# Performance work log

Hardware: AMD Instinct MI355X
Metric: run time of the kernel (lower is better)

The kernel has to match this reference:

```python
import math
import jax
import jax.numpy as jnp
from jax import lax

D_MODEL = 1024
BATCH = 8
SEQ = 4096
DEPTH = 2

HEAD_DIM = 64
ATTN_WIDTH = 3 * D_MODEL // 8
ATTN_HEADS = ATTN_WIDTH // HEAD_DIM
ATTN_GROUPS = ((128, 1), (512, 4), (2048, 16))
ATTN_HEADS_PER_GROUP = ATTN_HEADS // len(ATTN_GROUPS)
RWKV_WIDTH = 3 * D_MODEL // 8
RWKV_HEADS = RWKV_WIDTH // HEAD_DIM
DECAY_LORA = 64
AAA_LORA = 64
GATE_LORA = 128
RWKV_IN = 3 * RWKV_WIDTH + DECAY_LORA + AAA_LORA + GATE_LORA
RWKV_SPLITS = (RWKV_WIDTH, 2 * RWKV_WIDTH, 3 * RWKV_WIDTH,
               3 * RWKV_WIDTH + DECAY_LORA, 3 * RWKV_WIDTH + DECAY_LORA + AAA_LORA)
GN_EPS = 64e-5
SSM_WIDTH = D_MODEL // 4
SSM_GROUP_CH = 16
SSM_GROUPS = SSM_WIDTH // SSM_GROUP_CH
SSM_STATE = 64
STEP_MIN = 1e-3
STEP_MAX = 1e-1
N_BRANCH = 3
ATTN_IN = 3 * ATTN_WIDTH
RWKV_OFF = ATTN_IN
SSM_OFF = RWKV_OFF + RWKV_IN
GATE_OFF = SSM_OFF + SSM_WIDTH
N_IN = GATE_OFF + N_BRANCH * D_MODEL
FFN_HIDDEN = ((8 * D_MODEL + 3 * 256 - 1) // (3 * 256)) * 256
NORM_EPS = 1e-6


def rmsnorm(z, gain):
    zf = z.astype(jnp.float32)
    y = zf * lax.rsqrt(jnp.mean(zf * zf, axis=-1, keepdims=True) + NORM_EPS) * gain.astype(jnp.float32)
    return y.astype(z.dtype)


def token_shift(z):
    return jnp.pad(z, ((0, 0), (1, 0), (0, 0)))[:, :-1]


def dilated_window_attention(q, k, v, window, dilation):
    bsz, s, h, e = q.shape
    n_back = window // dilation
    span = n_back * dilation
    s_pad = -(-s // span) * span
    nb = s_pad // span

    def blocks(z):
        z = jnp.pad(z, ((0, 0), (0, s_pad - s), (0, 0), (0, 0)))
        return z.reshape(bsz, nb, n_back, dilation, h, e)

    def with_prev(z):
        prev = jnp.pad(z, ((0, 0), (1, 0), (0, 0), (0, 0), (0, 0), (0, 0)))[:, :-1]
        return jnp.concatenate([prev, z], axis=2)

    qb = blocks(q).astype(jnp.float32)
    kb = with_prev(blocks(k)).astype(jnp.float32)
    vb = with_prev(blocks(v)).astype(jnp.float32)
    scores = jnp.einsum('bnqrhe,bnkrhe->bnrhqk', qb, kb) * (e ** -0.5)
    qi = jnp.arange(n_back)[:, None]
    kj = jnp.arange(2 * n_back)[None, :]
    band = (kj >= qi) & (kj <= qi + n_back)
    has_prev = (jnp.arange(nb) > 0)[:, None, None] | (jnp.arange(2 * n_back) >= n_back)[None, None, :]
    mask = band[None] & has_prev
    scores = jnp.where(mask[None, :, None, None], scores, -jnp.inf)
    mx = jnp.max(scores, axis=-1, keepdims=True)
    p = jnp.exp(scores - mx)
    den = jnp.sum(p, axis=-1, keepdims=True)
    out = jnp.einsum('bnrhqk,bnkrhe->bnqrhe', p / den, vb)
    lse = (mx + jnp.log(den))[..., 0]
    out = out.reshape(bsz, s_pad, h, e)[:, :s]
    lse = jnp.transpose(lse, (0, 1, 4, 2, 3)).reshape(bsz, s_pad, h)[:, :s]
    return out, lse


def dilated_mixture_attention(p_attn):
    bsz, s, _ = p_attn.shape
    q, k, v = (t.reshape(bsz, s, ATTN_HEADS, HEAD_DIM) for t in jnp.split(p_attn, 3, axis=-1))
    outs, lses = [], []
    for g, (window, dilation) in enumerate(ATTN_GROUPS):
        hs = slice(g * ATTN_HEADS_PER_GROUP, (g + 1) * ATTN_HEADS_PER_GROUP)
        o, lse = dilated_window_attention(q[:, :, hs], k[:, :, hs], v[:, :, hs], window, dilation)
        outs.append(o)
        lses.append(lse)
    alpha = jax.nn.softmax(jnp.stack(lses, axis=0), axis=0)
    o = jnp.concatenate([o_g * alpha[g][..., None] for g, o_g in enumerate(outs)], axis=2)
    return o.reshape(bsz, s, ATTN_WIDTH)


def wkv7_scan(r, w, k, v, a, b):
    bsz, _, h, e = r.shape

    def step(state, inp):
        r_t, w_t, k_t, v_t, a_t, b_t = inp
        sa = jnp.einsum('bhij,bhj->bhi', state, a_t)
        state = (state * w_t[:, :, None, :] + sa[..., None] * b_t[:, :, None, :]
                 + v_t[..., None] * k_t[:, :, None, :])
        return state, jnp.einsum('bhij,bhj->bhi', state, r_t)

    xs = tuple(jnp.moveaxis(t, 1, 0) for t in (r, w, k, v, a, b))
    _, y = lax.scan(step, jnp.zeros((bsz, h, e, e), jnp.float32), xs)
    return jnp.moveaxis(y, 0, 1)


def rwkv7_time_mix(p_rwkv, shift_mix, w0, w2, a0, a2, g2, k_k, k_a, r_k, ln_w, ln_b):
    bsz, s, _ = p_rwkv.shape
    z = p_rwkv.astype(jnp.float32)
    z = z + (token_shift(z) - z) * shift_mix
    r, k, v, xw, xa, xg = jnp.split(z, RWKV_SPLITS, axis=-1)
    w = -jax.nn.softplus(-(w0 + jnp.tanh(xw) @ w2)) - 0.5
    decay = jnp.exp(-jnp.exp(w))
    a = jax.nn.sigmoid(a0 + xa @ a2)
    g = jax.nn.sigmoid(xg) @ g2

    def heads(t):
        return t.reshape(bsz, s, RWKV_HEADS, HEAD_DIM)

    kk = heads(k * k_k)
    kk = kk / jnp.maximum(jnp.linalg.norm(kk, axis=-1, keepdims=True), 1e-12)
    k = k * (1.0 + (a - 1.0) * k_a)
    r_h, k_h, v_h, a_h = heads(r), heads(k), heads(v), heads(a)
    y = wkv7_scan(r_h, heads(decay), k_h, v_h, -kk, kk * a_h)
    mu = jnp.mean(y, axis=-1, keepdims=True)
    var = jnp.mean(jnp.square(y - mu), axis=-1, keepdims=True)
    y = ((y - mu) * lax.rsqrt(var + GN_EPS)).reshape(bsz, s, RWKV_WIDTH) * ln_w + ln_b
    bonus = jnp.sum(r_h * k_h * r_k, axis=-1, keepdims=True) * v_h
    return (y + bonus.reshape(bsz, s, RWKV_WIDTH)) * g


def _complex_linear_combine(e1, e2):
    a1r, a1i, b1r, b1i = e1
    a2r, a2i, b2r, b2i = e2
    return (a2r * a1r - a2i * a1i, a2r * a1i + a2i * a1r,
            a2r * b1r - a2i * b1i + b2r, a2r * b1i + a2i * b1r + b2i)


def s5_glu(p_ssm, a_re, a_im, log_step, b_re, b_im, c_re, c_im, d_skip, w_val, w_gate):
    bsz, s, _ = p_ssm.shape
    u = p_ssm.astype(jnp.float32).reshape(bsz, s, SSM_GROUPS, SSM_GROUP_CH)
    lam_re = a_re.astype(jnp.float32)
    lam_im = a_im.astype(jnp.float32)
    step = jnp.exp(log_step.astype(jnp.float32))[:, None]
    mag = jnp.exp(lam_re * step)
    ang = lam_im * step
    abar_re, abar_im = mag * jnp.cos(ang), mag * jnp.sin(ang)
    inv = 1.0 / (lam_re * lam_re + lam_im * lam_im)
    f_re = ((abar_re - 1.0) * lam_re + abar_im * lam_im) * inv
    f_im = (abar_im * lam_re - (abar_re - 1.0) * lam_im) * inv
    bbar_re = f_re[..., None] * b_re - f_im[..., None] * b_im
    bbar_im = f_re[..., None] * b_im + f_im[..., None] * b_re
    bu_re = jnp.einsum('bsgc,gpc->bsgp', u, bbar_re)
    bu_im = jnp.einsum('bsgc,gpc->bsgp', u, bbar_im)
    shape = bu_re.shape
    _, _, x_re, x_im = lax.associative_scan(
        _complex_linear_combine,
        (jnp.broadcast_to(abar_re, shape), jnp.broadcast_to(abar_im, shape), bu_re, bu_im),
        axis=1)
    y = (jnp.einsum('bsgp,gcp->bsgc', x_re, c_re) - jnp.einsum('bsgp,gcp->bsgc', x_im, c_im)
         + d_skip.reshape(SSM_GROUPS, SSM_GROUP_CH) * u)
    zg = jax.nn.gelu(y.reshape(bsz, s, SSM_WIDTH))
    return (zg @ w_val) * jax.nn.sigmoid(zg @ w_gate)


def swiglu(u, w_gate_up, w_down):
    a, b = jnp.split(u @ w_gate_up, 2, axis=-1)
    return (jax.nn.silu(a) * b) @ w_down


def setup_inputs(seed: int = 0) -> dict:
    key = jax.random.key(seed)
    ks = iter(jax.random.split(key, 40))
    f32 = jnp.float32

    def nrm(shape, scale):
        return jax.random.normal(next(ks), shape, f32) * scale

    def uni(shape, lo, hi):
        return jax.random.uniform(next(ks), shape, f32, lo, hi)

    L, D = DEPTH, D_MODEL
    G, P, C = SSM_GROUPS, SSM_STATE, SSM_GROUP_CH
    return {
        "x": nrm((BATCH, SEQ, D), 1.0),
        "norm_mix": 1.0 + nrm((L, D), 0.02),
        "w_in": nrm((L, D, N_IN), D ** -0.5),
        "rwkv_shift_mix": uni((L, RWKV_IN), 0.0, 1.0),
        "rwkv_w0": uni((L, RWKV_WIDTH), -6.0, -1.0),
        "rwkv_w2": nrm((L, DECAY_LORA, RWKV_WIDTH), 0.1 * DECAY_LORA ** -0.5),
        "rwkv_a0": nrm((L, RWKV_WIDTH), 0.1),
        "rwkv_a2": nrm((L, AAA_LORA, RWKV_WIDTH), 0.5 * AAA_LORA ** -0.5),
        "rwkv_g2": nrm((L, GATE_LORA, RWKV_WIDTH), GATE_LORA ** -0.5),
        "rwkv_k_k": 0.85 + nrm((L, RWKV_WIDTH), 0.02),
        "rwkv_k_a": 1.0 + nrm((L, RWKV_WIDTH), 0.02),
        "rwkv_r_k": nrm((L, RWKV_HEADS, HEAD_DIM), 0.1),
        "rwkv_ln_w": 1.0 + nrm((L, RWKV_WIDTH), 0.02),
        "rwkv_ln_b": nrm((L, RWKV_WIDTH), 0.02),
        "ssm_a_re": -0.5 + nrm((L, G, P), 0.01),
        "ssm_a_im": jnp.pi * jnp.arange(P, dtype=f32) + nrm((L, G, P), 0.01),
        "ssm_log_step": uni((L, G), math.log(STEP_MIN), math.log(STEP_MAX)),
        "ssm_b_re": nrm((L, G, P, C), (2 * C) ** -0.5),
        "ssm_b_im": nrm((L, G, P, C), (2 * C) ** -0.5),
        "ssm_c_re": nrm((L, G, C, P), P ** -0.5),
        "ssm_c_im": nrm((L, G, C, P), P ** -0.5),
        "ssm_d": nrm((L, SSM_WIDTH), 1.0),
        "ssm_glu_val": nrm((L, SSM_WIDTH, SSM_WIDTH), SSM_WIDTH ** -0.5),
        "ssm_glu_gate": nrm((L, SSM_WIDTH, SSM_WIDTH), SSM_WIDTH ** -0.5),
        "w_branch_attn": nrm((L, ATTN_WIDTH, D), ATTN_WIDTH ** -0.5),
        "w_branch_rwkv": nrm((L, RWKV_WIDTH, D), RWKV_WIDTH ** -0.5),
        "w_branch_ssm": nrm((L, SSM_WIDTH, D), SSM_WIDTH ** -0.5),
        "w_out": nrm((L, D, D), D ** -0.5),
        "norm_ffn": 1.0 + nrm((L, D), 0.02),
        "ffn_w_gate_up": nrm((L, D, 2 * FFN_HIDDEN), D ** -0.5),
# ... rest of the reference not shown
```

## Files before the change

### kernel.hip

```cpp
#include <hip/hip_runtime.h>
#include <hip/hip_cooperative_groups.h>
#include <cstdio>
#include <cstdint>
namespace cg = cooperative_groups;
#ifndef ONE_LAUNCH
#define ONE_LAUNCH 1
#endif
namespace pg8 {
#define PG8_LAS __attribute__((address_space(3)))
typedef unsigned short bf16_t;
typedef short bf16x8 __attribute__((ext_vector_type(8)));
typedef float f32x4 __attribute__((ext_vector_type(4)));
typedef float f32x2 __attribute__((ext_vector_type(2)));
typedef unsigned u32x4 __attribute__((ext_vector_type(4)));
typedef unsigned u32x2 __attribute__((ext_vector_type(2)));
constexpr int BM = 256, BK = 64, HALF = 128, HTB = HALF * BK * 2  , STAGE_BYTES = 8 * HTB, NXCD = 8, WGM = 8;

__host__ __device__ __forceinline__ int lds_byte(int r, int c) { const int st = (r >> 4) * 2 + (c >> 5), rr = r & 15, cc = c & 31, ob = rr * 64 + cc * 2; return st * 1024 + (ob ^ (((ob >> 9) & 1) << 5)); }
__host__ __device__ __forceinline__ void stage_rc(int b, int& R, int& C) { const int st = b / 1024, sb = b % 1024, swz = sb ^ (((sb >> 9) & 1) << 5); R = (st >> 1) * 16 + swz / 64; C = (st & 1) * 32 + (swz % 64) / 2; }
__host__ __device__ __forceinline__ int perm32(int rho) { const int n = rho >> 4, i = rho & 15; return 8 * (i >> 2) + 4 * n + (i & 3); }

struct Unit { int pm, pn; };
constexpr size_t EP_XN = 68ull << 20, EP_PS = 132ull << 20, EP_GT = 308ull << 20, EP_SO = 404ull << 20, EP_BR = 421ull << 20;
struct Gemm { const bf16_t* A; const bf16_t* Bt; int N, K, lda; };

struct StaticOrder {
    static constexpr int nM = 128;
    int nN, G, c;
    __host__ __device__ void init(int N, int G_, int c_) { nN = N / BM; G = G_; c = c_; }
    __host__ __device__ bool next(int i, Unit& u) const {
        const int nwg = nM * nN;
        const long L = (long)i * G + c; if (L >= nwg) return false;
        int wgid = (int)L; { const int q = nwg / NXCD, r = nwg % NXCD, xcd = wgid % NXCD, off = wgid / NXCD; wgid = (xcd < r ? xcd * (q + 1) : r * (q + 1) + (xcd - r) * q) + off; }
        const int nig = WGM * nN, gid = wgid / nig, fm = gid * WGM, gsz = (nM - fm) < WGM ? (nM - fm) : WGM;
        u.pm = fm + ((wgid % nig) % gsz); u.pn = (wgid % nig) / gsz; return true;
    }
    __device__ __forceinline__ void a_ready(const Unit&) const {}
    __device__ __forceinline__ void done(const Unit&) const {}
};

__device__ __forceinline__ unsigned cvt_pk_bf16(float lo, float hi) { unsigned r; asm volatile("v_cvt_pk_bf16_f32 %0, %1, %2" : "=v"(r) : "v"(lo), "v"(hi)); return r; }
__device__ __forceinline__ float bf_lo(unsigned w) { return __uint_as_float(w << 16); }
__device__ __forceinline__ float bf_hi(unsigned w) { return __uint_as_float(w & 0xffff0000u); }
__device__ __forceinline__ float sigmoidf_(float x) { return __builtin_amdgcn_rcpf(1.0f + __expf(-x)); }


struct EpiAny;
__device__ __forceinline__ void epi_win(bf16_t* PS, unsigned char* GT, bf16_t* BRW, const f32x4 (&acc)[2][2][4][2], const Unit& u, int wr, int wc, int fr, int fq) {
        const int row0 = u.pm * BM + wr * 64 + fr;
        if (u.pn < 11) {
            const int col0 = u.pn * BM + wc * 32 + 8 * fq;
#pragma unroll
            for (int ai = 0; ai < 2; ++ai)
#pragma unroll
                for (int m = 0; m < 4; ++m) { bf16_t* rowp = PS + (size_t)(row0 + ai * HALF + m * 16) * 2816 + col0;
#pragma unroll
                    for (int bj = 0; bj < 2; ++bj) { const f32x4 v0 = acc[ai][bj][m][0], v1 = acc[ai][bj][m][1];
                        u32x4 w; w.x = cvt_pk_bf16(v0[0], v0[1]); w.y = cvt_pk_bf16(v0[2], v0[3]); w.z = cvt_pk_bf16(v1[0], v1[1]); w.w = cvt_pk_bf16(v1[2], v1[3]);
                        *(u32x4*)(rowp + bj * HALF) = w;
                        if (m == 3 && fr == 15) *(u32x4*)(BRW + (size_t)((row0 + ai * HALF + m * 16) >> 6) * 2816 + col0 + bj * HALF) = w; } }
        } else {
            const int col0 = (u.pn - 11) * BM + wc * 32 + 8 * fq;
#pragma unroll
            for (int ai = 0; ai < 2; ++ai)
#pragma unroll
                for (int m = 0; m < 4; ++m) { unsigned char* rowp = GT + (size_t)(row0 + ai * HALF + m * 16) * 3072 + col0;
#pragma unroll
                    for (int bj = 0; bj < 2; ++bj) { const f32x4 v0 = acc[ai][bj][m][0], v1 = acc[ai][bj][m][1];
                        unsigned q[8];
#pragma unroll
                        for (int k = 0; k < 4; ++k) { q[k] = (unsigned)(sigmoidf_(v0[k]) * 255.0f + 0.5f); q[4 + k] = (unsigned)(sigmoidf_(v1[k]) * 255.0f + 0.5f); }
                        u32x2 w; w.x = q[0] | (q[1] << 8) | (q[2] << 16) | (q[3] << 24); w.y = q[4] | (q[5] << 8) | (q[6] << 16) | (q[7] << 24);
                        *(u32x2*)(rowp + bj * HALF) = w; } }
        }
    }

__device__ __forceinline__ void epi_merge(bf16_t* MG, const unsigned char* GT, int gi, const f32x4 (&acc)[2][2][4][2], const Unit& u, int wr, int wc, int fr, int fq) {
        const int row0 = u.pm * BM + wr * 64 + fr, col0 = u.pn * BM + wc * 32 + 8 * fq;
#pragma unroll
        for (int ai = 0; ai < 2; ++ai)
#pragma unroll
            for (int m = 0; m < 4; ++m) { const size_t r = (size_t)(row0 + ai * HALF + m * 16);
#pragma unroll
                for (int bj = 0; bj < 2; ++bj) { const int c = col0 + bj * HALF;
                    const u32x2 gq = *(const u32x2*)(GT + r * 3072 + gi * 1024 + c);
                    float v[8];
#pragma unroll
                    for (int k = 0; k < 4; ++k) { v[k] = acc[ai][bj][m][0][k] * ((float)((gq.x >> (8 * k)) & 255u) * (1.0f / 255.0f)); v[4 + k] = acc[ai][bj][m][1][k] * ((float)((gq.y >> (8 * k)) & 255u) * (1.0f / 255.0f)); }
                    u32x4* dst = (u32x4*)(MG + r * 1024 + c);
                    if (gi > 0) { const u32x4 p = *dst;
                        v[0] += bf_lo(p.x); v[1] += bf_hi(p.x); v[2] += bf_lo(p.y); v[3] += bf_hi(p.y); v[4] += bf_lo(p.z); v[5] += bf_hi(p.z); v[6] += bf_lo(p.w); v[7] += bf_hi(p.w); }
                    u32x4 w; w.x = cvt_pk_bf16(v[0], v[1]); w.y = cvt_pk_bf16(v[2], v[3]); w.z = cvt_pk_bf16(v[4], v[5]); w.w = cvt_pk_bf16(v[6], v[7]);
                    *dst = w; } }
    }

__device__ __forceinline__ void epi_res(const float* base, float* out, const f32x4 (&acc)[2][2][4][2], const Unit& u, int wr, int wc, int fr, int fq) {
        const int row0 = u.pm * BM + wr * 64 + fr, col0 = u.pn * BM + wc * 32 + 4 * fq;
#pragma unroll
        for (int ai = 0; ai < 2; ++ai)
#pragma unroll
            for (int m = 0; m < 4; ++m) { const size_t off = (size_t)(row0 + ai * HALF + m * 16) * 1024 + col0;
#pragma unroll
                for (int bj = 0; bj < 2; ++bj)
#pragma unroll
                    for (int n = 0; n < 2; ++n) { const f32x4 b = *(const f32x4*)(base + off + bj * HALF + n * 16); *(f32x4*)(out + off + bj * HALF + n * 16) = b + acc[ai][bj][m][n]; } }
    }

template <int MODE> __device__ __forceinline__ void epi_pair(bf16_t* O, int ldo, const f32x4 (&acc)[2][2][4][2], const Unit& u, int wr, int wc, int fr, int fq) {
        const int row0 = u.pm * BM + wr * 64 + fr, col0 = u.pn * HALF + wc * 32 + 8 * fq;
#pragma unroll
        for (int ai = 0; ai < 2; ++ai)
#pragma unroll
            for (int m = 0; m < 4; ++m) { bf16_t* rowp = O + (size_t)(row0 + ai * HALF + m * 16) * ldo + col0;
                float v[8];
#pragma unroll
                for (int n = 0; n < 2; ++n)
#pragma unroll
                    for (int k = 0; k < 4; ++k) { const float a = acc[ai][0][m][n][k], b = acc[ai][1][m][n][k];
// ... 378 lines not shown
        const float lw = ln_w[hc], lb = ln_b[hc];
#pragma unroll
        for (int i = 0; i < 4; ++i) { const int t = F.wave + 8 * i; const int o = t * 64 + lane;
            const float y = YB[o]; const float mu = wave_sum(y) * (1.0f / 64.0f); const float dv = y - mu; const float var = wave_sum(dv * dv) * (1.0f / 64.0f);
            const float yn = dv * (1.0f / sqrtf(var + GN_EPS)) * lw + lb;
            const float out = (yn + BON[t] * ZV[o]) * GG[o];
            PS[(row0 + t) * PSW + C_RW + h * 64 + lane] = (bf16)f2bf(out); }
        __syncthreads();
    }
}

__device__ __forceinline__ float gelu_tanh(float x) { const float u = 0.7978845608028654f * (x + 0.044715f * x * x * x); const float th = 1.0f - 2.0f / (__expf(2.0f * u) + 1.0f); return 0.5f * x * (1.0f + th); }
__device__ __forceinline__ void ssm_v1(const KA& A, const Ctx& F, int l, int b, int g) {
    bf16* PS = (bf16*)(F.ws + WS_PS);
    float* L = (float*)F.lds;
    float* U = L, *XR = L + 1024, *XI = L + 1024 + 64 * 65, *CR = L + 1024 + 2 * 64 * 65, *CI = CR + 1024;
    const int tid = F.tid, lane = F.lane, p = lane;
    float are, aim, bre[16], bim[16];
    {
        const float step = __expf(A.in(16)[l * 16 + g]);
        const float lr = A.in(14)[(size_t)l * 1024 + g * 64 + p], li = A.in(15)[(size_t)l * 1024 + g * 64 + p];
        const float mag = __expf(lr * step), ang = li * step; float sn, cs; sincosf(ang, &sn, &cs);
        are = mag * cs; aim = mag * sn;
        const float inv = 1.0f / (lr * lr + li * li);
        const float fre = ((are - 1.0f) * lr + aim * li) * inv, fim = (aim * lr - (are - 1.0f) * li) * inv;
        const float* br = A.in(17) + (size_t)l * 16384 + (size_t)(g * 64 + p) * 16, *bi = A.in(18) + (size_t)l * 16384 + (size_t)(g * 64 + p) * 16;
#pragma unroll
        for (int c = 0; c < 16; ++c) { bre[c] = fre * br[c] - fim * bi[c]; bim[c] = fre * bi[c] + fim * br[c]; }
    }
    for (int e = tid; e < 1024; e += NTHREADS) { CR[e] = A.in(19)[(size_t)l * 16384 + g * 1024 + e]; CI[e] = A.in(20)[(size_t)l * 16384 + g * 1024 + e]; }
    const float* dsk = A.in(21) + l * 256 + g * 16;
    float xr = 0.f, xi = 0.f;
#pragma unroll 1
    for (int ch = 0; ch < SEQ / 64; ++ch) {
        const size_t row0 = (size_t)b * SEQ + ch * 64;
        for (int e = tid; e < 1024; e += NTHREADS) { const int t = e >> 4, c = e & 15; U[e] = bf2f(PS[(row0 + t) * PSW + C_SSM + g * 16 + c]); }
        __syncthreads();
#pragma unroll
        for (int i = 0; i < 8; ++i) { const int t = F.wave + 8 * i; float sr = 0.f, sii = 0.f;
#pragma unroll
            for (int c = 0; c < 16; ++c) { const float u = U[t * 16 + c]; sr += bre[c] * u; sii += bim[c] * u; }
            XR[t * 65 + p] = sr; XI[t * 65 + p] = sii; }
        __syncthreads();
        if (F.wave == 0) {
#pragma unroll 4
            for (int t = 0; t < 64; ++t) { const float nr = are * xr - aim * xi + XR[t * 65 + p], ni = are * xi + aim * xr + XI[t * 65 + p]; xr = nr; xi = ni; XR[t * 65 + p] = xr; XI[t * 65 + p] = xi; }
        }
        __syncthreads();
        { const int t = tid >> 3, c2 = (tid & 7) * 2;
#pragma unroll
          for (int q = 0; q < 2; ++q) { const int c = c2 + q; float y = 0.f;
#pragma unroll 4
              for (int pp = 0; pp < 64; ++pp) y += CR[c * 64 + pp] * XR[t * 65 + pp] - CI[c * 64 + pp] * XI[t * 65 + pp];
              y += dsk[c] * U[t * 16 + c];
              PS[(row0 + t) * PSW + C_SSM + g * 16 + c] = (bf16)f2bf(gelu_tanh(y)); } }
        __syncthreads();
    }
}
typedef short bf16x8_t __attribute__((ext_vector_type(8)));
typedef float f32x16 __attribute__((ext_vector_type(16)));
typedef short v4i16_t __attribute__((ext_vector_type(4)));
typedef __bf16 bf16x2_t __attribute__((ext_vector_type(2)));
typedef float f32x2_t __attribute__((ext_vector_type(2)));
__device__ __forceinline__ unsigned cvtpk(float lo, float hi) { f32x2_t v = {lo, hi}; bf16x2_t b = __builtin_convertvector(v, bf16x2_t); return __builtin_bit_cast(unsigned, b); }
__device__ __forceinline__ v4i16_t ds_tr16(const unsigned char* p) { return __builtin_amdgcn_ds_read_tr16_b64_v4i16((LAS v4i16_t*)p); }
__device__ __forceinline__ int crow16(int g, int hh) { return (g & 3) + 8 * (g >> 2) + 4 * hh; }

constexpr int ATT_VS = 96;
constexpr int ATT_ITEMS = BATCH * 6 * 16;

__device__ __forceinline__ void attn_v2(const KA& A, const Ctx& F, int l) {
    bf16* PS = (bf16*)(F.ws + WS_PS); float* LSE = (float*)(F.ws + WS_LSE);
    unsigned char* VI = F.lds;
    const int lane = F.lane, q = lane & 31, hh = lane >> 5, w = F.wave;
    unsigned* ctr = (unsigned*)(F.ws + WS_CTL) + CW_ATT + 64 * l + ((F.dry && (DRY_SEL & 2)) ? 32 : 0); volatile unsigned* slot = (volatile unsigned*)(F.lds + MISC_OFF + 64);
#pragma unroll 1
    for (;;) {
        if (F.tid == 0) *slot = __hip_atomic_fetch_add(ctr, 1u, __ATOMIC_RELAXED, __HIP_MEMORY_SCOPE_AGENT);
        __syncthreads();
        const int item = (int)*slot;
        if (item >= ATT_ITEMS) break;
        const int idx16 = item & 15, h = (item >> 4) % 6, b = item / 96;
        const int g = h >> 1, dsh = 2 * g, dil = 1 << dsh;
        const int bpr = 16 >> dsh, r = idx16 / bpr, i0 = (idx16 % bpr) * 256;
        const size_t tb = (size_t)b * SEQ + r;
#pragma unroll
        for (int ps = 0; ps < 6; ++ps) { const int row = (F.tid >> 3) + 64 * ps, ch = F.tid & 7; int ki = i0 - 128 + row; ki = ki < 0 ? 0 : ki;
            const v4u v = *(const v4u*)(PS + (tb + (size_t)ki * dil) * PSW + C_V + h * 64 + ch * 8);
            *(v4u*)(VI + (row * ATT_VS + ch * 8) * 2) = v; }
        bf16x8_t qf[4];
        { const bf16* qp = PS + (tb + (size_t)(i0 + 32 * w + q) * dil) * PSW + C_Q + h * 64 + 8 * hh;
#pragma unroll
          for (int s = 0; s < 4; ++s) qf[s] = *(const bf16x8_t*)(qp + 16 * s); }
        f32x16 p[5];
#pragma unroll
        for (int kt = 0; kt < 5; ++kt) {
            int ki = i0 + 32 * w - 128 + 32 * kt + q; ki = ki < 0 ? 0 : ki;
            const bf16* kp = PS + (tb + (size_t)ki * dil) * PSW + C_K + h * 64 + 8 * hh;
            bf16x8_t kf[4];
#pragma unroll
            for (int s = 0; s < 4; ++s) kf[s] = *(const bf16x8_t*)(kp + 16 * s);
            f32x16 acc = {};
#pragma unroll
            for (int s = 0; s < 4; ++s) acc = __builtin_amdgcn_mfma_f32_32x32x16_bf16(kf[s], qf[s], acc, 0, 0, 0);
            p[kt] = acc;
        }
        const int kbase = i0 + 32 * w - 128;
        float mx = -3.0e38f;
#pragma unroll
        for (int kt = 0; kt < 5; ++kt)
#pragma unroll
            for (int gq = 0; gq < 16; ++gq) { const int kl = crow16(gq, hh); const int dist = q + 128 - 32 * kt - kl;
                const bool ok = (dist >= 0) && (dist <= 128) && (kbase + 32 * kt + kl >= 0);
                const float s = ok ? p[kt][gq] : -3.0e38f; p[kt][gq] = s; mx = fmaxf(mx, s); }
        mx = xmax32(mx);
        const float sc = 0.125f * 1.4426950408889634f;
        float l = 0.f;
#pragma unroll
        for (int kt = 0; kt < 5; ++kt)
#pragma unroll
            for (int gq = 0; gq < 16; ++gq) { const float e = __builtin_amdgcn_exp2f((p[kt][gq] - mx) * sc); p[kt][gq] = e; l += e; }
        l = xsum32(l);
        __syncthreads();
        f32x16 o[2]; o[0] = f32x16{}; o[1] = f32x16{};
        const unsigned char* vb = VI + ((32 * w + 4 * hh + ((lane & 15) >> 2)) * ATT_VS + 16 * ((lane >> 4) & 1) + 4 * (lane & 3)) * 2;
#pragma unroll
        for (int kt = 0; kt < 5; ++kt)
#pragma unroll
            for (int s = 0; s < 2; ++s) {
                v4u pw; pw.x = cvtpk(p[kt][8 * s + 0], p[kt][8 * s + 1]); pw.y = cvtpk(p[kt][8 * s + 2], p[kt][8 * s + 3]); pw.z = cvtpk(p[kt][8 * s + 4], p[kt][8 * s + 5]); pw.w = cvtpk(p[kt][8 * s + 6], p[kt][8 * s + 7]);
                const bf16x8_t pb = __builtin_bit_cast(bf16x8_t, pw);
#pragma unroll
                for (int dt = 0; dt < 2; ++dt) {
                    const unsigned char* vp = vb + ((32 * kt + 16 * s) * ATT_VS + 32 * dt) * 2;
                    const v4i16_t lo = ds_tr16(vp), hi = ds_tr16(vp + 8 * ATT_VS * 2);
                    const bf16x8_t va = (bf16x8_t){lo[0], lo[1], lo[2], lo[3], hi[0], hi[1], hi[2], hi[3]};
                    o[dt] = __builtin_amdgcn_mfma_f32_32x32x16_bf16(va, pb, o[dt], 0, 0, 0);
                }
            }
        const float il = 1.0f / l;
        bf16* op = PS + (tb + (size_t)(i0 + 32 * w + q) * dil) * PSW + C_Q + h * 64 + 4 * hh;
#pragma unroll
        for (int dt = 0; dt < 2; ++dt)
#pragma unroll
            for (int g4 = 0; g4 < 4; ++g4) { v2u wv; wv.x = cvtpk(o[dt][4 * g4 + 0] * il, o[dt][4 * g4 + 1] * il); wv.y = cvtpk(o[dt][4 * g4 + 2] * il, o[dt][4 * g4 + 3] * il);
                if (!(F.dry && (DRY_SEL & 2))) *(v2u*)(op + 32 * dt + 8 * g4) = wv; }
        if (hh == 0 && !(F.dry && (DRY_SEL & 2))) LSE[(tb + (size_t)(i0 + 32 * w + q) * dil) * 6 + h] = mx * 0.125f + __logf(l);
        __syncthreads();
    }
}
constexpr int TS = 72;
constexpr int TILE = 64 * TS * 2;
constexpr int RL_A = 0 * TILE, RL_B = 1 * TILE, RL_K = 2 * TILE, RL_R = 3 * TILE, RL_V = 4 * TILE, RL_BH = 5 * TILE, RL_KH = 6 * TILE,
              RL_AK = 7 * TILE, RL_RB = 8 * TILE, RL_RK = 9 * TILE, RL_AABF = 10 * TILE, RL_E1 = RL_AABF + 16384, RL_E2 = RL_E1 + TILE, RL_E3 = RL_E2 + TILE, RL_END = RL_E3 + TILE;
constexpr int RL_D = RL_B, RL_LP = RL_K, RL_X = RL_E1, RL_M = RL_E2, RL_M2 = RL_E3, RL_S = RL_AK, RL_T = RL_K, RL_W = RL_E2, RL_U = RL_E3;
constexpr int RL_WLF = RL_AK, RL_ALF = RL_WLF + 16384, RL_GF = RL_ALF + 16384, RL_TOT = RL_GF + 16384;
static_assert(RL_END <= MISC_OFF && RL_TOT + 2048 <= MISC_OFF, "rwkv LDS map");
constexpr int RW_ITEMS = BATCH * 6 * 64;
#ifndef SEC
#define SEC 0xFFFF
#endif

__device__ __forceinline__ bf16x8_t ldfrag(const unsigned char* tile, int row, int s, int hh) { return *(const bf16x8_t*)(tile + (row * TS + 16 * s + 8 * hh) * 2); }
__device__ __forceinline__ bf16x8_t ldfrag_tr(const unsigned char* tile, int n0, int s, int lane) {
    const int hh = lane >> 5;
    const unsigned char* p = tile + ((16 * s + 8 * hh + ((lane & 15) >> 2)) * TS + n0 + 16 * ((lane >> 4) & 1) + 4 * (lane & 3)) * 2;
    const v4i16_t lo = ds_tr16(p), hi = ds_tr16(p + 4 * TS * 2);
    return (bf16x8_t){lo[0], lo[1], lo[2], lo[3], hi[0], hi[1], hi[2], hi[3]};
}
template <bool AT, bool BT> __device__ __forceinline__ f32x16 mmx(f32x16 acc, const unsigned char* At, int m0, const unsigned char* Bt, int n0, int ks0, int ks1, int lane) {
    const int r = lane & 31, hh = lane >> 5;
#pragma unroll
    for (int s = 0; s < 4; ++s) if (s >= ks0 && s < ks1) {
        const bf16x8_t a = AT ? ldfrag_tr(At, m0, s, lane) : ldfrag(At, m0 + r, s, hh);
        const bf16x8_t b = BT ? ldfrag_tr(Bt, n0, s, lane) : ldfrag(Bt, n0 + r, s, hh);
        acc = __builtin_amdgcn_mfma_f32_32x32x16_bf16(a, b, acc, 0, 0, 0); }
    return acc;
}
__device__ __forceinline__ void st_tileT(unsigned char* tile, int ncol, int m0, const f32x16& acc, int hh) {
#pragma unroll
    for (int g4 = 0; g4 < 4; ++g4) { v2u wv; wv.x = cvtpk(acc[4 * g4 + 0], acc[4 * g4 + 1]); wv.y = cvtpk(acc[4 * g4 + 2], acc[4 * g4 + 3]);
        *(v2u*)(tile + (ncol * TS + m0 + 8 * g4 + 4 * hh) * 2) = wv; }
}
__device__ __forceinline__ bf16x8_t pack8(const float (&z)[8]) { v4u pw; pw.x = cvtpk(z[0], z[1]); pw.y = cvtpk(z[2], z[3]); pw.z = cvtpk(z[4], z[5]); pw.w = cvtpk(z[6], z[7]); return __builtin_bit_cast(bf16x8_t, pw); }
__device__ __forceinline__ void unpack8(const v4u w, float (&z)[8]) { z[0] = bflo(w.x); z[1] = bfhi(w.x); z[2] = bflo(w.y); z[3] = bfhi(w.y); z[4] = bflo(w.z); z[5] = bfhi(w.z); z[6] = bflo(w.w); z[7] = bfhi(w.w); }

template <int ACT> __device__ __forceinline__ bf16x8_t lora_frag(const bf16* PS, size_t grow, bool first, int jcol, const float* mix) {
    float c[8], p[8];
    unpack8(*(const v4u*)(PS + grow * PSW + C_LORA + jcol), c);
    unpack8(*(const v4u*)(PS + (grow - (first ? 0 : 1)) * PSW + C_LORA + jcol), p);
    const f32x4 m0 = *(const f32x4*)(mix + 1152 + jcol), m1 = *(const f32x4*)(mix + 1152 + jcol + 4);
    float z[8];
#pragma unroll
    for (int e = 0; e < 8; ++e) { const float mm = e < 4 ? m0[e] : m1[e - 4]; const float pe = first ? 0.f : p[e]; float v = c[e] + (pe - c[e]) * mm;
        if (ACT == 1) v = 1.0f - 2.0f / (__expf(2.0f * v) + 1.0f); else if (ACT == 2) v = sigm(v);
        z[e] = v; }
    return pack8(z);
}

__device__ __forceinline__ void rwkv_p1(const KA& A, const Ctx& F, int l) {
    bf16* PS = (bf16*)(F.ws + WS_PS); const bf16* BRB = (const bf16*)(F.ws + WS_BR);
    unsigned char* L = F.lds;
    unsigned char* wl = F.ws + WS_W + (size_t)l * W_LAYER;
    const bf16* W2T = (const bf16*)(wl + WO_W2); const bf16* A2T = (const bf16*)(wl + WO_A2); const bf16* G2T = (const bf16*)(wl + WO_G2);
    const float* mix = A.in(3) + (size_t)l * 1408;
    int tid = F.tid, lane = F.lane, r32 = lane & 31, hh = lane >> 5; const int w = F.wave;
#ifdef SECD
    const int sec_ = F.dry ? SECD : 0xFFFF;
#else
    constexpr int sec_ = 0xFFFF;
#endif
    const bool wr_ = !(F.dry && (DRY_SEL & 1));
#define RW_FENCE() do { __syncthreads(); asm volatile("" : "+v"(tid)); lane = tid & 63; r32 = lane & 31; hh = lane >> 5; hc = h * 64 + lane; } while (0)
#pragma unroll 1
    for (int item = F.bid; item < RW_ITEMS; item += F.G) {
        const int j = item & 63, h = (item >> 6) % 6, b = item / 384;
        const size_t row0 = (size_t)b * SEQ + 64 * j;
        int hc = h * 64 + lane;
        if (sec_ & 1) {
            const int tl = (w & 3), ct = tl >> 1, tt = tl & 1;
            const size_t grow = row0 + 32 * tt + r32; const bool first = (j == 0) && (tt == 0) && (r32 == 0);
            if (w < 4) {
                f32x16 acc = {};
#pragma unroll
                for (int s = 0; s < 8; ++s) { const bf16x8_t af = *(const bf16x8_t*)(G2T + (size_t)(h * 64 + 32 * ct + r32) * 128 + 16 * s + 8 * hh);
                    acc = __builtin_amdgcn_mfma_f32_32x32x16_bf16(af, lora_frag<2>(PS, grow, first, 128 + 16 * s + 8 * hh, mix), acc, 0, 0, 0); }
                float* G = (float*)(L + RL_GF);
#pragma unroll
                for (int g4 = 0; g4 < 4; ++g4) *(f32x4*)(G + (32 * tt + r32) * 64 + 32 * ct + 8 * g4 + 4 * hh) = (f32x4){acc[4 * g4], acc[4 * g4 + 1], acc[4 * g4 + 2], acc[4 * g4 + 3]};
            } else {
                f32x16 accw = {}, acca = {};
#pragma unroll
                for (int s = 0; s < 4; ++s) {
                    const bf16x8_t wf = *(const bf16x8_t*)(W2T + (size_t)(h * 64 + 32 * ct + r32) * 64 + 16 * s + 8 * hh);
                    const bf16x8_t af = *(const bf16x8_t*)(A2T + (size_t)(h * 64 + 32 * ct + r32) * 64 + 16 * s + 8 * hh);
                    accw = __builtin_amdgcn_mfma_f32_32x32x16_bf16(wf, lora_frag<1>(PS, grow, first, 16 * s + 8 * hh, mix), accw, 0, 0, 0);
                    acca = __builtin_amdgcn_mfma_f32_32x32x16_bf16(af, lora_frag<0>(PS, grow, first, 64 + 16 * s + 8 * hh, mix), acca, 0, 0, 0); }
                float* WLp = (float*)(L + RL_WLF); float* ALp = (float*)(L + RL_ALF);
#pragma unroll
                for (int g4 = 0; g4 < 4; ++g4) { const int o = (32 * tt + r32) * 64 + 32 * ct + 8 * g4 + 4 * hh;
                    *(f32x4*)(WLp + o) = (f32x4){accw[4 * g4], accw[4 * g4 + 1], accw[4 * g4 + 2], accw[4 * g4 + 3]};
                    *(f32x4*)(ALp + o) = (f32x4){acca[4 * g4], acca[4 * g4 + 1], acca[4 * g4 + 2], acca[4 * g4 + 3]}; }
            }
        }
        float rr[8], kn[8], vv[8], kk[8], bb[8], eadd[8], lp[8];
        {
            const float mr = mix[hc], mk = mix[384 + hc], mv = mix[768 + hc];
            float pr, pk, pv;
            if (w == 0) { if (j == 0) { pr = 0.f; pk = 0.f; pv = 0.f; } else { const bf16* bp = BRB + (size_t)(b * 64 + j - 1) * PSW + C_RW + hc; pr = bf2f(bp[0]); pk = bf2f(bp[384]); pv = bf2f(bp[768]); } }
            else { const bf16* pp = PS + (row0 + 8 * w - 1) * PSW + C_RW + hc; pr = bf2f(pp[0]); pk = bf2f(pp[384]); pv = bf2f(pp[768]); }
            float cr[8], ck[8], cv[8];
#pragma unroll
            for (int i = 0; i < 8; ++i) { const bf16* cp = PS + (row0 + 8 * w + i) * PSW + C_RW + hc; cr[i] = bf2f(cp[0]); ck[i] = bf2f(cp[384]); cv[i] = bf2f(cp[768]); }
#pragma unroll
            for (int i = 0; i < 8; ++i) { rr[i] = cr[i] + (pr - cr[i]) * mr; kn[i] = ck[i] + (pk - ck[i]) * mk; vv[i] = cv[i] + (pv - cv[i]) * mv; pr = cr[i]; pk = ck[i]; pv = cv[i]; }
        }
        RW_FENCE();
        if (sec_ & 2) {
            const float* WLp = (const float*)(L + RL_WLF); const float* ALp = (const float*)(L + RL_ALF); const float* G = (const float*)(L + RL_GF); float* TOT = (float*)(L + RL_TOT);
            const float w0c = A.in(4)[l * 384 + hc], a0c = A.in(6)[l * 384 + hc], kkc = A.in(9)[l * 384 + hc], kac = A.in(10)[l * 384 + hc], rkc = A.in(11)[l * 384 + hc];
            const float lnw = A.in(12)[l * 384 + hc], lnb = A.in(13)[l * 384 + hc];
            bf16* EM = (bf16*)(F.ws + WS_REM) + (size_t)item * 4096;
            float run = 0.f;
#pragma unroll
            for (int i = 0; i < 8; ++i) { const int t = 8 * w + i; const int o = t * 64 + lane;
                const float x = -(w0c + WLp[o]); const float sp = (x > 20.f) ? x : __logf(1.0f + __expf(x)); const float wv = -sp - 0.5f;
                run += -__expf(wv); lp[i] = run;
                const float av = sigm(a0c + ALp[o]); const float gv = G[o];
                float kq = kn[i] * kkc; const float nrm = __builtin_amdgcn_sqrtf(wave_sum(kq * kq)); kq = kq * __builtin_amdgcn_rcpf(fmaxf(nrm, 1e-12f));
                const float knew = kn[i] * (1.0f + (av - 1.0f) * kac);
                const float bon = wave_sum(rr[i] * knew * rkc);
                kk[i] = kq; bb[i] = kq * av; kn[i] = knew;
                if (wr_) EM[o] = (bf16)f2bf(lnw * gv); eadd[i] = (lnb + bon * vv[i]) * gv; }
            TOT[w * 64 + lane] = run;
        }
        RW_FENCE();
        if (sec_ & 8) {
            const float* TOT = (const float*)(L + RL_TOT);
            float off = 0.f, cl = 0.f;
#pragma unroll
            for (int q = 0; q < 8; ++q) { const float tq = TOT[q * 64 + lane]; cl += tq; if (q < w) off += tq; }
            if (w == 7 && wr_) ((float*)(F.ws + WS_RGL))[(size_t)item * 64 + lane] = __expf(cl);
            bf16* At = (bf16*)(L + RL_A), *Bt = (bf16*)(L + RL_B), *Kt = (bf16*)(L + RL_K), *Rt = (bf16*)(L + RL_R), *Vt = (bf16*)(L + RL_V), *BHt = (bf16*)(L + RL_BH), *KHt = (bf16*)(L + RL_KH);
            float cp = off;
#pragma unroll
            for (int i = 0; i < 8; ++i) { const int o = (8 * w + i) * TS + lane;
                const float ct = off + lp[i];
                const float ep = __expf(cp), et = __expf(ct), ei = __expf(-ct), eh = __expf(cl - ct);
                At[o] = (bf16)f2bf(-kk[i] * ep); Rt[o] = (bf16)f2bf(rr[i] * et);
                Bt[o] = (bf16)f2bf(bb[i] * ei); Kt[o] = (bf16)f2bf(kn[i] * ei);
                Vt[o] = (bf16)f2bf(vv[i]); BHt[o] = (bf16)f2bf(bb[i] * eh); KHt[o] = (bf16)f2bf(kn[i] * eh);
                cp = ct; }
        }
        RW_FENCE();
        if (sec_ & 16) {
#pragma unroll
        for (int rep = 0; rep < 2; ++rep) { const int job = w + 8 * rep, prod = job >> 2, tt = (job >> 1) & 1, st = job & 1;
            f32x16 acc = {};
            acc = mmx<false, false>(acc, L + ((prod & 1) ? RL_K : RL_B), 32 * st, L + ((prod & 2) ? RL_R : RL_A), 32 * tt, 0, 4, lane);
            const int t = 32 * tt + r32; const int incl = prod >> 1;
#pragma unroll
            for (int g = 0; g < 16; ++g) { const int s = 32 * st + crow16(g, hh); if (!(s < t + incl)) acc[g] = 0.f; }
            if (prod == 0) { float* AF = (float*)(L + RL_AABF);
#pragma unroll
                for (int g4 = 0; g4 < 4; ++g4) *(f32x4*)(AF + t * 64 + 32 * st + 8 * g4 + 4 * hh) = (f32x4){acc[4 * g4], acc[4 * g4 + 1], acc[4 * g4 + 2], acc[4 * g4 + 3]};
            } else st_tileT(L + (prod == 1 ? RL_AK : (prod == 2 ? RL_RB : RL_RK)), t, 32 * st, acc, hh);
        } }
        RW_FENCE();
        if (sec_ & 32) {
            const float* AF = (const float*)(L + RL_AABF); bf16* Dt = (bf16*)(L + RL_D); bf16* LPt = (bf16*)(L + RL_LP);
            if (w == 0) {
                const int I = lane >> 4, jc = lane & 15; float x[16];
#pragma unroll
                for (int r = 0; r < 16; ++r) { float s = (r == jc) ? 1.f : 0.f;
#pragma unroll
                    for (int q = 0; q < 16; ++q) if (q < r) s += AF[(16 * I + r) * 64 + 16 * I + q] * x[q];
                    x[r] = s; Dt[(16 * I + r) * TS + 16 * I + jc] = (bf16)f2bf(s); }
            } else if (w < 4) {
                for (int o = tid - 64; o < 4096; o += 192) { const int t = o >> 6, s = o & 63; const bool offd = (t >> 4) != (s >> 4);
                    LPt[t * TS + s] = ((t >> 4) > (s >> 4)) ? (bf16)f2bf(AF[o]) : (bf16)0; if (offd) Dt[t * TS + s] = (bf16)0; }
            } else { const int tl = w - 4, it = tl >> 1, tt = tl & 1;
                f32x16 acc = {};
                acc = mmx<true, false>(acc, L + RL_V, 32 * it, L + RL_AK, 32 * tt, 0, tt ? 4 : 2, lane);
                st_tileT(L + RL_X, 32 * tt + r32, 32 * it, acc, hh); }
        }
        RW_FENCE();
        if (sec_ & 32) {
#pragma unroll 1
            for (int stg = 0; stg < 4; ++stg) {
                const int pt = (stg == 0) ? RL_LP : (stg == 1 ? RL_M : (stg == 2 ? RL_M2 : RL_D));
                const int qt = (stg == 0) ? RL_D : (stg == 3 ? RL_S : RL_M);
                const int dt = (stg == 0) ? RL_M : (stg == 1 ? RL_M2 : (stg == 2 ? RL_S : RL_T));
                if (w < 3) { const int st = (w == 2) ? 1 : 0, tt = (w == 0) ? 0 : 1;
                    f32x16 acc = {};
                    acc = mmx<true, false>(acc, L + pt, 32 * st, L + qt, 32 * tt, 2 * st, 2 * tt + 2, lane);
                    const int t = 32 * tt + r32;
                    if (stg == 2) {
                        const bf16* Mt = (const bf16*)(L + RL_M); const bf16* M2t = (const bf16*)(L + RL_M2);
#pragma unroll
                        for (int g4 = 0; g4 < 4; ++g4) { const int s0 = 32 * st + 8 * g4 + 4 * hh; const v2u mv = *(const v2u*)(Mt + t * TS + s0), m2v = *(const v2u*)(M2t + t * TS + s0);
                            const bool lowt = (tt > st);
                            acc[4 * g4 + 0] += bflo(mv.x) + bflo(m2v.x) + ((s0 + 0 == t) ? 1.f : 0.f); acc[4 * g4 + 1] += bfhi(mv.x) + bfhi(m2v.x) + ((s0 + 1 == t) ? 1.f : 0.f);
                            acc[4 * g4 + 2] += bflo(mv.y) + bflo(m2v.y) + ((s0 + 2 == t) ? 1.f : 0.f); acc[4 * g4 + 3] += bfhi(mv.y) + bfhi(m2v.y) + ((s0 + 3 == t) ? 1.f : 0.f); (void)lowt; }
                    }
                    st_tileT(L + dt, t, 32 * st, acc, hh); }
                RW_FENCE();
            }
        }
        if (sec_ & 64) { const int mat = w >> 2, tl = w & 3, nt = tl >> 1, tt = tl & 1;
          f32x16 acc = {};
          acc = mmx<true, false>(acc, L + (mat ? RL_X : RL_A), 32 * nt, L + RL_T, 32 * tt, 0, tt ? 4 : 2, lane);
          st_tileT(L + (mat ? RL_U : RL_W), 32 * tt + r32, 32 * nt, acc, hh); }
        RW_FENCE();
        if (sec_ & 128) { const int tl = w & 3, ta = tl >> 1, tb2 = tl & 1;
          if (w < 4) {
              f32x16 acc = {};
              acc = mmx<true, true>(acc, L + RL_W, 32 * ta, L + RL_BH, 32 * tb2, 0, 4, lane);
              bf16* MC = (bf16*)(F.ws + WS_RMC) + (size_t)item * 4096;
#pragma unroll
              for (int g4 = 0; g4 < 4; ++g4) { v2u wv; wv.x = cvtpk(acc[4 * g4], acc[4 * g4 + 1]); wv.y = cvtpk(acc[4 * g4 + 2], acc[4 * g4 + 3]); if (wr_) *(v2u*)(MC + (32 * tb2 + r32) * 64 + 32 * ta + 8 * g4 + 4 * hh) = wv; }
              f32x16 an = {};
              an = mmx<true, true>(an, L + RL_BH, 32 * ta, L + RL_U, 32 * tb2, 0, 4, lane);
              an = mmx<true, true>(an, L + RL_KH, 32 * ta, L + RL_V, 32 * tb2, 0, 4, lane);
              bf16* NT = (bf16*)(F.ws + WS_RNT) + (size_t)item * 4096;
#pragma unroll
              for (int g4 = 0; g4 < 4; ++g4) { v2u wv; wv.x = cvtpk(an[4 * g4], an[4 * g4 + 1]); wv.y = cvtpk(an[4 * g4 + 2], an[4 * g4 + 3]); if (wr_) *(v2u*)(NT + (32 * tb2 + r32) * 64 + 32 * ta + 8 * g4 + 4 * hh) = wv; }
          } else {
              f32x16 acc = {};
              acc = mmx<true, false>(acc, L + RL_W, 32 * ta, L + RL_RB, 32 * tb2, 0, tb2 ? 4 : 2, lane);
              const int t = 32 * tb2 + r32; const bf16* Rt = (const bf16*)(L + RL_R);
              bf16* qd = PS + (row0 + t) * PSW + C_RW + h * 64;
#pragma unroll
              for (int g4 = 0; g4 < 4; ++g4) { const int c0 = 32 * ta + 8 * g4 + 4 * hh; const v2u rv = *(const v2u*)(Rt + t * TS + c0);
                  v2u wv; wv.x = cvtpk(acc[4 * g4] + bflo(rv.x), acc[4 * g4 + 1] + bfhi(rv.x)); wv.y = cvtpk(acc[4 * g4 + 2] + bflo(rv.y), acc[4 * g4 + 3] + bfhi(rv.y)); if (wr_) *(v2u*)(qd + c0) = wv; }
              f32x16 ay = {};
              ay = mmx<true, false>(ay, L + RL_U, 32 * ta, L + RL_RB, 32 * tb2, 0, tb2 ? 4 : 2, lane);
              ay = mmx<true, false>(ay, L + RL_V, 32 * ta, L + RL_RK, 32 * tb2, 0, tb2 ? 4 : 2, lane);
              bf16* yd = PS + (row0 + t) * PSW + C_RW + 384 + h * 64;
#pragma unroll
              for (int g4 = 0; g4 < 4; ++g4) { v2u wv; wv.x = cvtpk(ay[4 * g4], ay[4 * g4 + 1]); wv.y = cvtpk(ay[4 * g4 + 2], ay[4 * g4 + 3]); if (wr_) *(v2u*)(yd + 32 * ta + 8 * g4 + 4 * hh) = wv; }
          }
#pragma unroll
          for (int i = 0; i < 8; ++i) { if (wr_) PS[(row0 + 8 * w + i) * PSW + C_RW + 768 + hc] = (bf16)f2bf(eadd[i]); }
        }
        RW_FENCE();
    }
#undef RW_FENCE
}

constexpr int RW_PF = 4;
constexpr size_t WS_RHS = WS_XN;
struct ScanOps { bf16x8_t mf[4]; f32x4 gl[4]; v2u nv[4]; };
__device__ __forceinline__ void scan_load(ScanOps& o, const unsigned char* ws, int item, int ta, int tb2, int r32, int hh) {
    const bf16* MC = (const bf16*)(ws + WS_RMC) + (size_t)item * 4096; const bf16* NT = (const bf16*)(ws + WS_RNT) + (size_t)item * 4096; const float* GL = (const float*)(ws + WS_RGL) + (size_t)item * 64;
#pragma unroll
    for (int s = 0; s < 4; ++s) o.mf[s] = *(const bf16x8_t*)(MC + (32 * ta + r32) * 64 + 16 * s + 8 * hh);
#pragma unroll
    for (int g4 = 0; g4 < 4; ++g4) { const int c0 = 32 * ta + 8 * g4 + 4 * hh; o.gl[g4] = *(const f32x4*)(GL + c0); o.nv[g4] = *(const v2u*)(NT + (32 * tb2 + r32) * 64 + c0); }
}
__device__ __forceinline__ void rwkv_scan(const KA& A, const Ctx& F, int l, int b, int h) {
    unsigned char* L = F.lds;
    const int tid = F.tid, lane = F.lane, w = F.wave, r32 = lane & 31, hh = lane >> 5;
    for (int o = tid; o < 2 * 9216 / 4; o += NTHREADS) ((unsigned*)L)[o] = 0u;
    __syncthreads();
    const bool act = w < 4;
    const int ta = (w >> 1) & 1, tb2 = w & 1;
    const int item0 = (b * 6 + h) * 64;
    bf16* HS = (bf16*)(F.ws + WS_RHS) + (size_t)item0 * 4096;
    f32x16 Hacc = {};
    ScanOps ops[RW_PF];
#pragma unroll
    for (int p = 0; p < RW_PF; ++p) if (act) scan_load(ops[p], F.ws, item0 + p, ta, tb2, r32, hh);
#pragma unroll 1
    for (int j0 = 0; j0 < 64; j0 += RW_PF) {
#pragma unroll
        for (int p = 0; p < RW_PF; ++p) { const int j = j0 + p;
            const unsigned char* HBc = L + (p & 1) * 9216; unsigned char* HBn = L + ((p + 1) & 1) * 9216;
            if (act) {
            if (!(F.dry && (DRY_SEL & 2))) {
#pragma unroll
                for (int g4 = 0; g4 < 4; ++g4) { v2u wv; wv.x = cvtpk(Hacc[4 * g4], Hacc[4 * g4 + 1]); wv.y = cvtpk(Hacc[4 * g4 + 2], Hacc[4 * g4 + 3]); *(v2u*)(HS + (size_t)j * 4096 + (32 * tb2 + r32) * 64 + 32 * ta + 8 * g4 + 4 * hh) = wv; } }
            const ScanOps cur = ops[p];
            if (j + RW_PF < 64) scan_load(ops[p], F.ws, item0 + j + RW_PF, ta, tb2, r32, hh);
#pragma unroll
            for (int g4 = 0; g4 < 4; ++g4) { Hacc[4 * g4 + 0] = Hacc[4 * g4 + 0] * cur.gl[g4][0] + bflo(cur.nv[g4].x); Hacc[4 * g4 + 1] = Hacc[4 * g4 + 1] * cur.gl[g4][1] + bfhi(cur.nv[g4].x);
                Hacc[4 * g4 + 2] = Hacc[4 * g4 + 2] * cur.gl[g4][2] + bflo(cur.nv[g4].y); Hacc[4 * g4 + 3] = Hacc[4 * g4 + 3] * cur.gl[g4][3] + bfhi(cur.nv[g4].y); }
#pragma unroll
            for (int s = 0; s < 4; ++s) Hacc = __builtin_amdgcn_mfma_f32_32x32x16_bf16(cur.mf[s], ldfrag(HBc, 32 * tb2 + r32, s, hh), Hacc, 0, 0, 0);
            st_tileT(HBn, 32 * tb2 + r32, 32 * ta, Hacc, hh);
            }
            asm volatile("s_waitcnt lgkmcnt(0)" ::: "memory");
            __builtin_amdgcn_s_barrier();
            asm volatile("" ::: "memory");
        }
    }
}

__device__ __forceinline__ void rwkv_p3(const KA& A, const Ctx& F) {
    bf16* PS = (bf16*)(F.ws + WS_PS);
    const int lane = F.lane, w = F.wave, r32 = lane & 31, hh = lane >> 5, tb2 = w & 1;
#pragma unroll 1
    for (int it4 = F.bid; it4 < RW_ITEMS / 4; it4 += F.G) {
        const int item = it4 * 4 + (w >> 1); const int j = item & 63, h = (item >> 6) % 6, b = item / 384;
        const size_t row0 = (size_t)b * SEQ + 64 * j;
        const int t = 32 * tb2 + r32;
        const bf16* qd = PS + (row0 + t) * PSW + C_RW + h * 64; const bf16* yd = qd + 384; const bf16* ed = qd + 768; const bf16* EM = (const bf16*)(F.ws + WS_REM) + (size_t)item * 4096 + t * 64;
        const bf16* HS = (const bf16*)(F.ws + WS_RHS) + (size_t)item * 4096;
        bf16x8_t qf[4], hf[2][4];
#pragma unroll
        for (int s = 0; s < 4; ++s) { qf[s] = *(const bf16x8_t*)(qd + 16 * s + 8 * hh); hf[0][s] = *(const bf16x8_t*)(HS + r32 * 64 + 16 * s + 8 * hh); hf[1][s] = *(const bf16x8_t*)(HS + (32 + r32) * 64 + 16 * s + 8 * hh); }
        f32x16 y[2]; v2u em[2][4], ea[2][4];
#pragma unroll
        for (int it = 0; it < 2; ++it)
#pragma unroll
            for (int g4 = 0; g4 < 4; ++g4) { const int i0 = 32 * it + 8 * g4 + 4 * hh; const v2u yv = *(const v2u*)(yd + i0); em[it][g4] = *(const v2u*)(EM + i0); ea[it][g4] = *(const v2u*)(ed + i0);
                y[it][4 * g4] = bflo(yv.x); y[it][4 * g4 + 1] = bfhi(yv.x); y[it][4 * g4 + 2] = bflo(yv.y); y[it][4 * g4 + 3] = bfhi(yv.y); }
#pragma unroll
        for (int it = 0; it < 2; ++it)
#pragma unroll
            for (int s = 0; s < 4; ++s) y[it] = __builtin_amdgcn_mfma_f32_32x32x16_bf16(hf[it][s], qf[s], y[it], 0, 0, 0);
        float s1 = 0.f, s2 = 0.f;
#pragma unroll
        for (int it = 0; it < 2; ++it)
#pragma unroll
            for (int g = 0; g < 16; ++g) { s1 += y[it][g]; s2 += y[it][g] * y[it][g]; }
        s1 = xsum32(s1); s2 = xsum32(s2);
        const float mu = s1 * (1.0f / 64.0f); const float var = fmaxf(s2 * (1.0f / 64.0f) - mu * mu, 0.f); const float rs = 1.0f / sqrtf(var + GN_EPS);
        bf16* od = PS + (row0 + t) * PSW + C_RW + h * 64;
// ... 278 lines not shown
```

Baseline: 3.665 ms.

## Reuse LoRA input fragments across RWKV heads and lighten barriers

The RWKV prep loop now iterates over (batch, chunk) groups and loops over the six heads inside, loading the token-shifted LoRA input fragments once per group into registers instead of once per head. Block barriers in attention and RWKV are replaced by an LDS-only waitcnt plus s_barrier, which skips waiting on outstanding global memory operations. The GEMM tile-order mapping is simplified to shift/mask arithmetic that hard-codes the XCD grouping, and the attention item decode uses shifts. Holding eight extra fragment vectors raises register pressure, and having fewer, larger work items can worsen load balance across blocks.

Result: faster. 3.570 ms (-2.6%).

```diff
diff --git a/kernel.hip b/kernel.hip
--- a/kernel.hip
+++ b/kernel.hip
@@ -29,11 +29,9 @@
     int nN, G, c;
     __host__ __device__ void init(int N, int G_, int c_) { nN = N / BM; G = G_; c = c_; }
     __host__ __device__ bool next(int i, Unit& u) const {
-        const int nwg = nM * nN;
-        const long L = (long)i * G + c; if (L >= nwg) return false;
-        int wgid = (int)L; { const int q = nwg / NXCD, r = nwg % NXCD, xcd = wgid % NXCD, off = wgid / NXCD; wgid = (xcd < r ? xcd * (q + 1) : r * (q + 1) + (xcd - r) * q) + off; }
-        const int nig = WGM * nN, gid = wgid / nig, fm = gid * WGM, gsz = (nM - fm) < WGM ? (nM - fm) : WGM;
-        u.pm = fm + ((wgid % nig) % gsz); u.pn = (wgid % nig) / gsz; return true;
+        const int L = i * G + c; if (L >= nM * nN) return false;
+        const int xcd = L & 7, off = L >> 3, nig = 8 * nN, hi = (off >= nig) ? 1 : 0, rem = off - hi * nig;
+        u.pm = (2 * xcd + hi) * 8 + (rem & 7); u.pn = rem >> 3; return true;
     }
     __device__ __forceinline__ void a_ready(const Unit&) const {}
     __device__ __forceinline__ void done(const Unit&) const {}
@@ -578,7 +576,7 @@
         if (item >= ATT_ITEMS) break;
         const int idx16 = item & 15, h = (item >> 4) % 6, b = item / 96;
         const int g = h >> 1, dsh = 2 * g, dil = 1 << dsh;
-        const int bpr = 16 >> dsh, r = idx16 / bpr, i0 = (idx16 % bpr) * 256;
+        const int bpr = 16 >> dsh, r = idx16 >> (4 - dsh), i0 = (idx16 & (bpr - 1)) * 256;
         const size_t tb = (size_t)b * SEQ + r;
 #pragma unroll
         for (int ps = 0; ps < 6; ++ps) { const int row = (F.tid >> 3) + 64 * ps, ch = F.tid & 7; int ki = i0 - 128 + row; ki = ki < 0 ? 0 : ki;
@@ -617,7 +615,7 @@
 #pragma unroll
             for (int gq = 0; gq < 16; ++gq) { const float e = __builtin_amdgcn_exp2f((p[kt][gq] - mx) * sc); p[kt][gq] = e; l += e; }
         l = xsum32(l);
-        __syncthreads();
+        asm volatile("s_waitcnt lgkmcnt(0)" ::: "memory"); __builtin_amdgcn_s_barrier(); asm volatile("" ::: "memory");
         f32x16 o[2]; o[0] = f32x16{}; o[1] = f32x16{};
         const unsigned char* vb = VI + ((32 * w + 4 * hh + ((lane & 15) >> 2)) * ATT_VS + 16 * ((lane >> 4) & 1) + 4 * (lane & 3)) * 2;
 #pragma unroll
@@ -642,7 +640,7 @@
             for (int g4 = 0; g4 < 4; ++g4) { v2u wv; wv.x = cvtpk(o[dt][4 * g4 + 0] * il, o[dt][4 * g4 + 1] * il); wv.y = cvtpk(o[dt][4 * g4 + 2] * il, o[dt][4 * g4 + 3] * il);
                 if (!(F.dry && (DRY_SEL & 2))) *(v2u*)(op + 32 * dt + 8 * g4) = wv; }
         if (hh == 0 && !(F.dry && (DRY_SEL & 2))) LSE[(tb + (size_t)(i0 + 32 * w + q) * dil) * 6 + h] = mx * 0.125f + __logf(l);
-        __syncthreads();
+        asm volatile("s_waitcnt lgkmcnt(0)" ::: "memory"); __builtin_amdgcn_s_barrier(); asm volatile("" ::: "memory");
     }
 }
 constexpr int TS = 72;
@@ -707,20 +705,32 @@
     constexpr int sec_ = 0xFFFF;
 #endif
     const bool wr_ = !(F.dry && (DRY_SEL & 1));
-#define RW_FENCE() do { __syncthreads(); asm volatile("" : "+v"(tid)); lane = tid & 63; r32 = lane & 31; hh = lane >> 5; hc = h * 64 + lane; } while (0)
-#pragma unroll 1
-    for (int item = F.bid; item < RW_ITEMS; item += F.G) {
-        const int j = item & 63, h = (item >> 6) % 6, b = item / 384;
-        const size_t row0 = (size_t)b * SEQ + 64 * j;
+#define RW_FENCE() do { asm volatile("s_waitcnt lgkmcnt(0)" ::: "memory"); __builtin_amdgcn_s_barrier(); asm volatile("" : "+v"(tid) :: "memory");     \
+    lane = tid & 63; r32 = lane & 31; hh = lane >> 5; hc = h * 64 + lane; } while (0)
+#pragma unroll 1
+    for (int grp = F.bid; grp < RW_ITEMS / 6; grp += F.G) {
+      const int j = grp & 63, b = grp >> 6;
+      const size_t row0 = (size_t)b * SEQ + 64 * j;
+      bf16x8_t xf[8];
+      { const int tt = w & 1; const size_t grow = row0 + 32 * tt + r32; const bool first = (j == 0) && (tt == 0) && (r32 == 0);
+        if (w < 4) {
+#pragma unroll
+            for (int s = 0; s < 8; ++s) xf[s] = lora_frag<2>(PS, grow, first, 128 + 16 * s + 8 * hh, mix);
+        } else {
+#pragma unroll
+            for (int s = 0; s < 4; ++s) { xf[s] = lora_frag<1>(PS, grow, first, 16 * s + 8 * hh, mix); xf[4 + s] = lora_frag<0>(PS, grow, first, 64 + 16 * s + 8 * hh, mix); }
+        } }
+#pragma unroll 1
+      for (int h = 0; h < 6; ++h) {
+        const int item = (b * 6 + h) * 64 + j;
         int hc = h * 64 + lane;
         if (sec_ & 1) {
             const int tl = (w & 3), ct = tl >> 1, tt = tl & 1;
-            const size_t grow = row0 + 32 * tt + r32; const bool first = (j == 0) && (tt == 0) && (r32 == 0);
             if (w < 4) {
                 f32x16 acc = {};
 #pragma unroll
                 for (int s = 0; s < 8; ++s) { const bf16x8_t af = *(const bf16x8_t*)(G2T + (size_t)(h * 64 + 32 * ct + r32) * 128 + 16 * s + 8 * hh);
-                    acc = __builtin_amdgcn_mfma_f32_32x32x16_bf16(af, lora_frag<2>(PS, grow, first, 128 + 16 * s + 8 * hh, mix), acc, 0, 0, 0); }
+                    acc = __builtin_amdgcn_mfma_f32_32x32x16_bf16(af, xf[s], acc, 0, 0, 0); }
                 float* G = (float*)(L + RL_GF);
 #pragma unroll
                 for (int g4 = 0; g4 < 4; ++g4) *(f32x4*)(G + (32 * tt + r32) * 64 + 32 * ct + 8 * g4 + 4 * hh) = (f32x4){acc[4 * g4], acc[4 * g4 + 1], acc[4 * g4 + 2], acc[4 * g4 + 3]};
@@ -730,8 +740,8 @@
                 for (int s = 0; s < 4; ++s) {
                     const bf16x8_t wf = *(const bf16x8_t*)(W2T + (size_t)(h * 64 + 32 * ct + r32) * 64 + 16 * s + 8 * hh);
                     const bf16x8_t af = *(const bf16x8_t*)(A2T + (size_t)(h * 64 + 32 * ct + r32) * 64 + 16 * s + 8 * hh);
-                    accw = __builtin_amdgcn_mfma_f32_32x32x16_bf16(wf, lora_frag<1>(PS, grow, first, 16 * s + 8 * hh, mix), accw, 0, 0, 0);
-                    acca = __builtin_amdgcn_mfma_f32_32x32x16_bf16(af, lora_frag<0>(PS, grow, first, 64 + 16 * s + 8 * hh, mix), acca, 0, 0, 0); }
+                    accw = __builtin_amdgcn_mfma_f32_32x32x16_bf16(wf, xf[s], accw, 0, 0, 0);
+                    acca = __builtin_amdgcn_mfma_f32_32x32x16_bf16(af, xf[4 + s], acca, 0, 0, 0); }
                 float* WLp = (float*)(L + RL_WLF); float* ALp = (float*)(L + RL_ALF);
 #pragma unroll
                 for (int g4 = 0; g4 < 4; ++g4) { const int o = (32 * tt + r32) * 64 + 32 * ct + 8 * g4 + 4 * hh;
@@ -880,6 +890,7 @@
           for (int i = 0; i < 8; ++i) { if (wr_) PS[(row0 + 8 * w + i) * PSW + C_RW + 768 + hc] = (bf16)f2bf(eadd[i]); }
         }
         RW_FENCE();
+      }
     }
 #undef RW_FENCE
 }
```
